# Kernel optimization log

Hardware: AMD Instinct MI355X
Metric: run time of the kernel (lower is better)

Reference implementation:

```python
"""Hybrid decoder layer with parallel head groups (Hymba-style integration).

Per layer (pre-RMSNorm residual sub-layers):
  1. token mixing: one combined input projection of RMSNorm(x) whose columns are
     partitioned between two head groups that read the same normalised input:
       - forgetting attention (FoX): 8 heads x 64, QK-norm, data-dependent
         forget-gate cumulative-sum logit bias, causal, swept in 128-query blocks
       - S5 diagonal state space: 512 channels in 32 groups of 16, each group
         driving one 64-dim complex-diagonal state (MIMO), ZOH discretisation,
         lax.associative_scan over positions, y = Re(C x) + D u, GELU then GLU
     each group output is RMS-normalised, concatenated, one output projection.
  2. cross-attention (4 heads x 256, QK-norm) into 256 memory tokens mem.
  3. gated MLP with a causal depthwise width-3 convolution on the gate branch
     before SiLU (ConvFFN / MixFFN style).
Inputs: x (BATCH, SEQ, D_MODEL), mem (BATCH, 256, D_MODEL), per-layer params
stacked on a leading DEPTH axis. Output: (BATCH, SEQ, D_MODEL).
"""
import math
import jax, jax.numpy as jnp
from jax import lax

D_MODEL = 1024
BATCH = 16
SEQ = 2048
DEPTH = 1

N_MEM = 256
FOX_WIDTH = D_MODEL // 2
HEAD_DIM = 64
N_FOX_HEADS = FOX_WIDTH // HEAD_DIM
Q_BLOCK = 128
S5_WIDTH = D_MODEL - FOX_WIDTH
S5_GROUP_CH = 16
S5_GROUPS = S5_WIDTH // S5_GROUP_CH
S5_STATE = 64
N_X_HEADS = 4
X_HEAD_DIM = D_MODEL // N_X_HEADS
D_FF = 128 * ((8 * D_MODEL // 3 + 127) // 128)
CONV_W = 3
IN_COLS = 3 * FOX_WIDTH + N_FOX_HEADS + S5_WIDTH
EPS = 1e-6


def _rms_norm(x, g):
    xf = x.astype(jnp.float32)
    y = xf * lax.rsqrt(jnp.mean(xf * xf, axis=-1, keepdims=True) + EPS)
    return (y * g.astype(jnp.float32)).astype(x.dtype)


def _fox_attention(q, k, v, log_f):
    """q, k, v: (B, H, L, Dh); log_f: (B, H, L) float32 log forget gates."""
    L = q.shape[2]
    c = jnp.cumsum(log_f, axis=-1)
    scale = HEAD_DIM ** -0.5
    outs = []
    for blk in range(L // Q_BLOCK):
        qs = blk * Q_BLOCK
        ke = qs + Q_BLOCK
        s = jnp.einsum('bhqd,bhkd->bhqk', q[:, :, qs:ke], k[:, :, :ke]).astype(jnp.float32) * scale
        s = s + c[:, :, qs:ke, None] - c[:, :, None, :ke]
        mask = jnp.arange(ke)[None, :] <= (qs + jnp.arange(Q_BLOCK))[:, None]
        s = jnp.where(mask, s, -jnp.inf)
        p = jax.nn.softmax(s, axis=-1).astype(v.dtype)
        outs.append(jnp.einsum('bhqk,bhkd->bhqd', p, v[:, :, :ke]))
    return jnp.concatenate(outs, axis=2)


def _cdiag_combine(left, right):
    """Associative combine for x_t = a_t * x_{t-1} + b_t with complex a, b as (re, im)."""
    a1r, a1i, b1r, b1i = left
    a2r, a2i, b2r, b2i = right
    ar = a2r * a1r - a2i * a1i
    ai = a2r * a1i + a2i * a1r
    br = a2r * b1r - a2i * b1i + b2r
    bi = a2r * b1i + a2i * b1r + b2i
    return (ar, ai, br, bi)


def _s5(u, a_re, a_im, log_dt, b_re, b_im, c_re, c_im, d):
    """u: (B, L, S5_WIDTH). Returns Re(C x_t) + D u_t, shape (B, L, S5_WIDTH), float32."""
    Bsz, L, _ = u.shape
    uf = u.astype(jnp.float32).reshape(Bsz, L, S5_GROUPS, S5_GROUP_CH)
    ar = a_re.astype(jnp.float32)
    ai = a_im.astype(jnp.float32)
    dt = jnp.exp(log_dt.astype(jnp.float32))[:, None]
    mag = jnp.exp(ar * dt)
    lb_r = mag * jnp.cos(ai * dt)
    lb_i = mag * jnp.sin(ai * dt)
    den = ar * ar + ai * ai
    nr = lb_r - 1.0
    coef_r = (nr * ar + lb_i * ai) / den
    coef_i = (lb_i * ar - nr * ai) / den
    br = b_re.astype(jnp.float32)
    bi = b_im.astype(jnp.float32)
    bb_r = coef_r[:, :, None] * br - coef_i[:, :, None] * bi
    bb_i = coef_r[:, :, None] * bi + coef_i[:, :, None] * br
    bu_r = jnp.einsum('blgc,gpc->lbgp', uf, bb_r)
    bu_i = jnp.einsum('blgc,gpc->lbgp', uf, bb_i)
    a_r = jnp.broadcast_to(lb_r[None, None], (L, 1, S5_GROUPS, S5_STATE))
    a_i = jnp.broadcast_to(lb_i[None, None], (L, 1, S5_GROUPS, S5_STATE))
    _, _, xr, xi = lax.associative_scan(_cdiag_combine, (a_r, a_i, bu_r, bu_i), axis=0)
    y = (jnp.einsum('lbgp,gcp->blgc', xr, c_re.astype(jnp.float32))
         - jnp.einsum('lbgp,gcp->blgc', xi, c_im.astype(jnp.float32))
         + d.astype(jnp.float32) * uf)
    return y.reshape(Bsz, L, S5_WIDTH)


def _causal_dwconv(a, w, b):
    """a: (B, L, C); w: (CONV_W, C), last tap multiplies the current position; b: (C,)."""
    L = a.shape[1]
    ap = jnp.pad(a, ((0, 0), (CONV_W - 1, 0), (0, 0)))
    out = b
    for i in range(CONV_W):
        out = out + w[i] * ap[:, i:i + L]
    return out


def setup_inputs(seed: int = 0) -> dict:
    key = jax.random.key(seed)
    ks = jax.random.split(key, 40)
    f32 = jnp.float32

    def nrm(k, shape, scale):
        return jax.random.normal(k, shape, f32) * scale

    def gain(k, shape):
        return 1.0 + 0.02 * jax.random.normal(k, shape, f32)

    Ld = DEPTH
    n_idx = jnp.arange(S5_STATE, dtype=f32)
    inp = {
        "x": jax.random.normal(ks[0], (BATCH, SEQ, D_MODEL), f32),
        "mem": jax.random.normal(ks[1], (BATCH, N_MEM, D_MODEL), f32),
        "norm_mix": gain(ks[2], (Ld, D_MODEL)),
        "w_in": nrm(ks[3], (Ld, D_MODEL, IN_COLS), D_MODEL ** -0.5),
        "fox_q_norm": gain(ks[4], (Ld, HEAD_DIM)),
        "fox_k_norm": gain(ks[5], (Ld, HEAD_DIM)),
        "fox_f_bias": 3.0 + 0.5 * jax.random.normal(ks[6], (Ld, N_FOX_HEADS), f32),
        "s5_a_re": -0.5 + 0.01 * jax.random.normal(ks[7], (Ld, S5_GROUPS, S5_STATE), f32),
        "s5_a_im": math.pi * n_idx[None, None, :] + 0.01 * jax.random.normal(ks[8], (Ld, S5_GROUPS, S5_STATE), f32),
        "s5_log_dt": jax.random.uniform(ks[9], (Ld, S5_GROUPS), f32, math.log(1e-3), math.log(1e-1)),
        "s5_b_re": nrm(ks[10], (Ld, S5_GROUPS, S5_STATE, S5_GROUP_CH), (2 * S5_GROUP_CH) ** -0.5),
        "s5_b_im": nrm(ks[11], (Ld, S5_GROUPS, S5_STATE, S5_GROUP_CH), (2 * S5_GROUP_CH) ** -0.5),
        "s5_c_re": nrm(ks[12], (Ld, S5_GROUPS, S5_GROUP_CH, S5_STATE), (2 * S5_STATE) ** -0.5),
        "s5_c_im": nrm(ks[13], (Ld, S5_GROUPS, S5_GROUP_CH, S5_STATE), (2 * S5_STATE) ** -0.5),
        "s5_d": nrm(ks[14], (Ld, S5_GROUPS, S5_GROUP_CH), 1.0),
        "s5_w_glu": nrm(ks[15], (Ld, S5_WIDTH, S5_WIDTH), S5_WIDTH ** -0.5),
        "s5_b_glu": nrm(ks[16], (Ld, S5_WIDTH), 0.02),
        "out_norm_fox": gain(ks[17], (Ld, FOX_WIDTH)),
        "out_norm_s5": gain(ks[18], (Ld, S5_WIDTH)),
        "w_out": nrm(ks[19], (Ld, D_MODEL, D_MODEL), D_MODEL ** -0.5),
        "norm_cross": gain(ks[20], (Ld, D_MODEL)),
        "norm_mem": gain(ks[21], (Ld, D_MODEL)),
        "w_xq": nrm(ks[22], (Ld, D_MODEL, D_MODEL), D_MODEL ** -0.5),
        "w_xkv": nrm(ks[23], (Ld, D_MODEL, 2 * D_MODEL), D_MODEL ** -0.5),
        "xq_norm": gain(ks[24], (Ld, X_HEAD_DIM)),
        "xk_norm": gain(ks[25], (Ld, X_HEAD_DIM)),
        "w_xo": nrm(ks[26], (Ld, D_MODEL, D_MODEL), D_MODEL ** -0.5),
        "norm_ffn": gain(ks[27], (Ld, D_MODEL)),
        "w_ffn_up": nrm(ks[28], (Ld, D_MODEL, 2 * D_FF), D_MODEL ** -0.5),
        "ffn_conv_w": nrm(ks[29], (Ld, CONV_W, D_FF), CONV_W ** -0.5),
        "ffn_conv_b": nrm(ks[30], (Ld, D_FF), 0.02),
        "w_ffn_down": nrm(ks[31], (Ld, D_FF, D_MODEL), D_FF ** -0.5),
    }
    return inp


def reference(x, mem, norm_mix, w_in, fox_q_norm, fox_k_norm, fox_f_bias,
              s5_a_re, s5_a_im, s5_log_dt, s5_b_re, s5_b_im, s5_c_re, s5_c_im,
              s5_d, s5_w_glu, s5_b_glu, out_norm_fox, out_norm_s5, w_out,
              norm_cross, norm_mem, w_xq, w_xkv, xq_norm, xk_norm, w_xo,
              norm_ffn, w_ffn_up, ffn_conv_w, ffn_conv_b, w_ffn_down):
    Bsz, L, _ = x.shape
    h = x
    for l in range(DEPTH):
        hn = _rms_norm(h, norm_mix[l])
        proj = hn @ w_in[l]
        q, k, v, f_logit, u = jnp.split(
            proj, [FOX_WIDTH, 2 * FOX_WIDTH, 3 * FOX_WIDTH, 3 * FOX_WIDTH + N_FOX_HEADS], axis=-1)
        q = _rms_norm(q.reshape(Bsz, L, N_FOX_HEADS, HEAD_DIM), fox_q_norm[l]).transpose(0, 2, 1, 3)
        k = _rms_norm(k.reshape(Bsz, L, N_FOX_HEADS, HEAD_DIM), fox_k_norm[l]).transpose(0, 2, 1, 3)
        v = v.reshape(Bsz, L, N_FOX_HEADS, HEAD_DIM).transpose(0, 2, 1, 3)
        log_f = jax.nn.log_sigmoid(f_logit.astype(jnp.float32) + fox_f_bias[l].astype(jnp.float32))
        fox = _fox_attention(q, k, v, log_f.transpose(0, 2, 1))
        fox = fox.transpose(0, 2, 1, 3).reshape(Bsz, L, FOX_WIDTH)

        y = _s5(u, s5_a_re[l], s5_a_im[l], s5_log_dt[l], s5_b_re[l], s5_b_im[l],
                s5_c_re[l], s5_c_im[l], s5_d[l])
        y = jax.nn.gelu(y)
        y = y * jax.nn.sigmoid(y @ s5_w_glu[l].astype(jnp.float32) + s5_b_glu[l].astype(jnp.float32))
        y = y.astype(h.dtype)

        mixed = jnp.concatenate([_rms_norm(fox, out_norm_fox[l]), _rms_norm(y, out_norm_s5[l])], axis=-1)
        h = h + mixed @ w_out[l]

        hn = _rms_norm(h, norm_cross[l])
        mn = _rms_norm(mem, norm_mem[l])
        xq = _rms_norm((hn @ w_xq[l]).reshape(Bsz, L, N_X_HEADS, X_HEAD_DIM), xq_norm[l])
        xk, xv = jnp.split(mn @ w_xkv[l], 2, axis=-1)
        xk = _rms_norm(xk.reshape(Bsz, N_MEM, N_X_HEADS, X_HEAD_DIM), xk_norm[l])
        xv = xv.reshape(Bsz, N_MEM, N_X_HEADS, X_HEAD_DIM)
        s = jnp.einsum('bqhd,bmhd->bhqm', xq, xk).astype(jnp.float32) * (X_HEAD_DIM ** -0.5)
        p = jax.nn.softmax(s, axis=-1).astype(xv.dtype)
        xo = jnp.einsum('bhqm,bmhd->bqhd', p, xv).reshape(Bsz, L, D_MODEL)
        h = h + xo @ w_xo[l]

        hn = _rms_norm(h, norm_ffn[l])
        gate, up = jnp.split(hn @ w_ffn_up[l], 2, axis=-1)
        gate = _causal_dwconv(gate, ffn_conv_w[l], ffn_conv_b[l])
        h = h + (jax.nn.silu(gate) * up) @ w_ffn_down[l]
    return h
```

## Files before the change

kernel.hip:

```cpp
#include <hip/hip_runtime.h>
#include <hip/hip_cooperative_groups.h>
#include <hip/hip_bf16.h>
#include <cstdio>
#include <cstdint>
#include <cmath>
namespace cg = cooperative_groups;

constexpr int BATCH = 16, SEQ = 2048, DM = 1024, T = BATCH * SEQ;
constexpr int NMEM = 256, TM = BATCH * NMEM;
constexpr int FOXW = 512, HD = 64, NFH = 8;
constexpr int S5W = 512, S5G = 32, S5C = 16, S5P = 64;
constexpr int NXH = 4, XHD = 256;
constexpr int DFF = 2816;
constexpr int INCOLS = 2056;
constexpr float EPS = 1e-6f;
constexpr int TC = 32, NCH = SEQ / TC;
constexpr int UGP = TC * 16 + 128;
constexpr float LOG2E = 1.4426950408889634f;
constexpr float C2Q = 0.125f * LOG2E;

#define LAS __attribute__((address_space(3)))
typedef unsigned short bf16_t;
typedef short bf16x8 __attribute__((ext_vector_type(8)));
typedef float f32x4 __attribute__((ext_vector_type(4)));
// ... 112 lines not shown
                    for (int n = 0; n < 2; ++n) acc[a][b][m][n] = (f32x4){0.f, 0.f, 0.f, 0.f};
        cur = nxt; cA = nA; cB = nB; ++ui;
        if (wr == 1) PG8_BAR;
    }
    PG8_WAIT_V(0);
    PG8_BAR;
#undef PG8_SA
#undef PG8_SB
#undef PG8_STAGE
#undef PG8_LDA
#undef PG8_LDB
#undef PG8_MMA
#undef PG8_WAIT_V
#undef PG8_WAIT_L
#undef PG8_BAR
#undef PG8_SCHED
}
}
using pg8::Unit;

enum OrderKind { OK_PLAIN = 0, OK_S5E, OK_S5Y, OK_XS, OK_XO };
template <int kind> struct GOrder {
    int nM, nN, nwg, G, c, lda, ldb;
    __device__ __forceinline__ void init(int nM_, int nN_, int G_, int c_, int lda_, int ldb_) { nM = nM_; nN = nN_; nwg = nM_ * nN_; G = G_; c = c_; lda = lda_; ldb = ldb_; }
    __device__ __forceinline__ bool next(int i, Unit& u) const {
        const long L = (long)i * G + c; if (L >= nwg) return false;
        const int l = (int)L;
        if constexpr (kind == OK_PLAIN) {
            int wgid = l; { const int q = nwg / 8, r = nwg % 8, xcd = wgid % 8, off = wgid / 8; wgid = (xcd < r ? xcd * (q + 1) : r * (q + 1) + (xcd - r) * q) + off; }
            const int nig = 8 * nN, gid = wgid / nig, fm = gid * 8, gsz = (nM - fm) < 8 ? (nM - fm) : 8;
            u.pm = fm + ((wgid % nig) % gsz); u.pn = (wgid % nig) / gsz;
            u.offA = (long)u.pm * 256 * lda * 2; u.offB = (long)u.pn * 256 * ldb * 2;
        } else if constexpr (kind == OK_S5E) {
            const int kq = l & 1, pmm = (l >> 1) & 3, gg = l >> 3;
            u.pm = gg * 4 + pmm; u.pn = kq;
            u.offA = ((long)u.pm * 256 * UGP + kq * 256) * 2; u.offB = ((long)gg * 256 * 512 + kq * 256) * 2;
        } else if constexpr (kind == OK_S5Y) {
            const int pn = l & 1, pmm = (l >> 1) & 3, gg = l >> 3;
            u.pm = gg * 4 + pmm; u.pn = pn;
            u.offA = (long)u.pm * 256 * UGP * 2; u.offB = ((long)gg * 512 + pn * 256) * UGP * 2;
        } else if constexpr (kind == OK_XS) {
            const int h = l & 3, pm = l >> 2, b = pm >> 3;
            u.pm = pm; u.pn = h;
            u.offA = ((long)pm * 256 * DM + h * 256) * 2; u.offB = ((long)b * 256 * DM + h * 256) * 2;
        } else {
            const int h = l & 3, pm = l >> 2, b = pm >> 3;
            u.pm = pm; u.pn = h;
            u.offA = ((long)pm * 256 * DM + h * 256) * 2; u.offB = ((long)h * 256 * TM + b * 256) * 2;
        }
        return true;
    }
};

enum EpiKind { EK_PROJ = 0, EK_MEMK, EK_MEMVT, EK_S5E, EK_S5Y, EK_GLU, EK_WOUT, EK_XQ, EK_XS, EK_XO, EK_WXO, EK_UP, EK_DOWN, EK_GATE, EK_UPACT };
    __device__ __forceinline__ u32x4 pack8(const f32x4 a, const f32x4 b) { u32x4 w; w.x = pk2(a[0], a[1]); w.y = pk2(a[2], a[3]); w.z = pk2(b[0], b[1]); w.w = pk2(b[2], b[3]); return w; }
    __device__ __forceinline__ float gelu_t(float y) { const float z = 0.7978845608028654f * (y + 0.044715f * y * y * y); const float e = __expf(2.f * z); const float th = 1.f - 2.f / (e + 1.f); return 0.5f * y * (1.f + th); }
    __device__ __forceinline__ float sigm(float z) { return 1.f / (1.f + __expf(-z)); }
    __device__ __forceinline__ float ssq8(const f32x4 a, const f32x4 b) { return (a[0] * a[0] + a[1] * a[1]) + (a[2] * a[2] + a[3] * a[3]) + (b[0] * b[0] + b[1] * b[1]) + (b[2] * b[2] + b[3] * b[3]); }

template <int kind> struct Epi {
    void* p0; void* p1; void* p2; void* p3; const void* c0; const void* c1; const void* c2;
    __device__ __forceinline__ void operator()(const f32x4 (&acc)[2][2][4][2], const Unit& u, int wr, int wc, int fr, int fq) const {
        const int rbase = u.pm * 256 + wr * 64 + fr;
        const int cl0 = wc * 32 + 8 * fq;
        switch (kind) {
        case EK_PROJ: {
            const int pn = u.pn;
            if (pn < 4) {
                const bool isq = pn < 2; bf16_t* dst = (bf16_t*)(isq ? p0 : p1); const float* gptr = (const float*)(isq ? c0 : c1); const float post = isq ? C2Q : 1.f;
                const int head = 4 * (pn & 1) + wc;
#pragma unroll
                for (int ai = 0; ai < 2; ++ai)
#pragma unroll
                    for (int m = 0; m < 4; ++m) {
                        float ss = ssq8(acc[ai][0][m][0], acc[ai][0][m][1]) + ssq8(acc[ai][1][m][0], acc[ai][1][m][1]);
                        ss = red_fq(ss);
                        const float sc = rsqrtf(ss * (1.f / 64.f) + EPS) * post;
                        const size_t row = (size_t)(rbase + ai * 128 + m * 16);
#pragma unroll
                        for (int bj = 0; bj < 2; ++bj)
                            *(u32x4*)(dst + row * 512 + head * 64 + 32 * bj + 8 * fq) = pack8(acc[ai][bj][m][0] * sc * *(const f32x4*)(gptr + 32 * bj + 8 * fq), acc[ai][bj][m][1] * sc * *(const f32x4*)(gptr + 32 * bj + 8 * fq + 4));
                    }
            } else if (pn < 6) {
                bf16_t* dst = (bf16_t*)p2;
#pragma unroll
                for (int ai = 0; ai < 2; ++ai)
#pragma unroll
                    for (int m = 0; m < 4; ++m) { const size_t row = (size_t)(rbase + ai * 128 + m * 16);
#pragma unroll
                        for (int bj = 0; bj < 2; ++bj) *(u32x4*)(dst + row * 512 + (pn - 4) * 256 + bj * 128 + cl0) = pack8(acc[ai][bj][m][0], acc[ai][bj][m][1]); }
            } else {
                bf16_t* dst = (bf16_t*)p3;
#pragma unroll
                for (int ai = 0; ai < 2; ++ai)
#pragma unroll
                    for (int m = 0; m < 4; ++m) { const int row = rbase + ai * 128 + m * 16; const int b = row >> 11, t = row & 2047, ch = t >> 5, s = t & 31;
#pragma unroll
                        for (int bj = 0; bj < 2; ++bj) { const int f = (pn - 6) * 256 + bj * 128 + cl0; const int gI = f >> 4, cc = f & 15;
                            *(u32x4*)(dst + ((size_t)(gI * 1024 + b * 64 + ch)) * UGP + s * 16 + cc) = pack8(acc[ai][bj][m][0], acc[ai][bj][m][1]); } }
            }
        } break;
        case EK_MEMK: {
            bf16_t* dst = (bf16_t*)p0; float* sq = (float*)p1;
#pragma unroll
            for (int ai = 0; ai < 2; ++ai)
#pragma unroll
                for (int m = 0; m < 4; ++m) { const size_t row = (size_t)(rbase + ai * 128 + m * 16);
                    float ss = ssq8(acc[ai][0][m][0], acc[ai][0][m][1]) + ssq8(acc[ai][1][m][0], acc[ai][1][m][1]);
                    ss = red_fq(ss);
                    if (fq == 0) sq[row * 16 + u.pn * 4 + wc] = ss;
#pragma unroll
                    for (int bj = 0; bj < 2; ++bj) *(u32x4*)(dst + row * DM + u.pn * 256 + bj * 128 + cl0) = pack8(acc[ai][bj][m][0], acc[ai][bj][m][1]); }
        } break;
        case EK_MEMVT: {
// ... 140 lines not shown
#pragma unroll
                    for (int bj = 0; bj < 2; ++bj) { const size_t off = row * DM + u.pn * 256 + bj * 128 + cl0;
                        const f32x4 a = acc[ai][bj][m][0] + *(const f32x4*)(out + off), c = acc[ai][bj][m][1] + *(const f32x4*)(out + off + 4);
                        *(f32x4*)(out + off) = a; *(f32x4*)(out + off + 4) = c; } }
        } break;
        case EK_GATE: {
            bf16_t* G = (bf16_t*)p0; const float* s2 = (const float*)c0;
#pragma unroll
            for (int ai = 0; ai < 2; ++ai)
#pragma unroll
                for (int m = 0; m < 4; ++m) { const size_t row = (size_t)(rbase + ai * 128 + m * 16);
                    const f32x4 t0 = *(const f32x4*)(s2 + row * 16), t1 = *(const f32x4*)(s2 + row * 16 + 4), t2 = *(const f32x4*)(s2 + row * 16 + 8), t3 = *(const f32x4*)(s2 + row * 16 + 12);
                    const float tot = ((t0[0] + t0[1]) + (t0[2] + t0[3])) + ((t1[0] + t1[1]) + (t1[2] + t1[3])) + ((t2[0] + t2[1]) + (t2[2] + t2[3])) + ((t3[0] + t3[1]) + (t3[2] + t3[3]));
                    const float rs = rsqrtf(tot * (1.f / DM) + EPS);
#pragma unroll
                    for (int bj = 0; bj < 2; ++bj) *(u32x4*)(G + row * DFF + u.pn * 256 + bj * 128 + cl0) = pack8(acc[ai][bj][m][0] * rs, acc[ai][bj][m][1] * rs); }
        } break;
        case EK_UPACT: {
            bf16_t* A = (bf16_t*)p0; const float* rs2 = (const float*)c0; const bf16_t* G = (const bf16_t*)c1; const float* cw = (const float*)c2; const float* cbv = (const float*)p1;
            u32x4 upk[2][4][2];
#pragma unroll
            for (int ai = 0; ai < 2; ++ai)
#pragma unroll
                for (int m = 0; m < 4; ++m) { const float rs = rs2[rbase + ai * 128 + m * 16];
#pragma unroll
                    for (int bj = 0; bj < 2; ++bj) upk[ai][m][bj] = pack8(acc[ai][bj][m][0] * rs, acc[ai][bj][m][1] * rs); }
            asm volatile("" ::: "memory");
#pragma unroll
            for (int bj = 0; bj < 2; ++bj) { const int j0 = u.pn * 256 + bj * 128 + cl0;
                float w0[8], w1[8], w2[8], bb[8];
#pragma unroll
                for (int i = 0; i < 2; ++i) { const f32x4 a0 = *(const f32x4*)(cw + j0 + 4 * i), a1 = *(const f32x4*)(cw + DFF + j0 + 4 * i), a2 = *(const f32x4*)(cw + 2 * DFF + j0 + 4 * i), a3 = *(const f32x4*)(cbv + j0 + 4 * i);
#pragma unroll
                    for (int q = 0; q < 4; ++q) { w0[4 * i + q] = a0[q]; w1[4 * i + q] = a1[q]; w2[4 * i + q] = a2[q]; bb[4 * i + q] = a3[q]; } }
#pragma unroll
                for (int ai = 0; ai < 2; ++ai)
#pragma unroll
                    for (int m = 0; m < 4; ++m) { const int row = rbase + ai * 128 + m * 16; const int ts = row & 2047; const size_t off = (size_t)row * DFF + j0;
                        const u32x4 g0 = *(const u32x4*)(G + off);
                        u32x4 g1 = *(const u32x4*)(G + off - (ts >= 1 ? DFF : 0));
                        u32x4 g2 = *(const u32x4*)(G + off - (ts >= 2 ? 2 * DFF : 0));
                        const unsigned k1 = ts >= 1 ? 0xffffffffu : 0u, k2 = ts >= 2 ? 0xffffffffu : 0u;
                        g1 = g1 & k1; g2 = g2 & k2;
                        const u32x4 uu = upk[ai][m][bj];
                        float r[8];
#pragma unroll
                        for (int q = 0; q < 4; ++q) { const unsigned a2 = g2[q], a1 = g1[q], a0 = g0[q], u0 = uu[q];
                            const float z0 = bb[2 * q] + w0[2 * q] * bflo(a2) + w1[2 * q] * bflo(a1) + w2[2 * q] * bflo(a0);
                            const float z1 = bb[2 * q + 1] + w0[2 * q + 1] * bfhi(a2) + w1[2 * q + 1] * bfhi(a1) + w2[2 * q + 1] * bfhi(a0);
                            r[2 * q] = z0 * sigm(z0) * bflo(u0); r[2 * q + 1] = z1 * sigm(z1) * bfhi(u0); }
                        u32x4 o; o.x = pk2(r[0], r[1]); o.y = pk2(r[2], r[3]); o.z = pk2(r[4], r[5]); o.w = pk2(r[6], r[7]);
                        *(u32x4*)(A + off) = o;
                        if ((m & 1) == 1) asm volatile("" ::: "memory"); } }
        } break;
        default: break;
        }
    }
};

namespace attn_body {
using bf16=__hip_bfloat16;
using s16x4=__attribute__((ext_vector_type(4)))short;
using f32x16=__attribute__((ext_vector_type(16)))float;
constexpr int NHEAD=NFH,D=64,ADM=NHEAD*D;
constexpr int NW=8,QBLK=32,QB=QBLK*NW,KVBLK=64,NQB=SEQ/QB;
__device__ __forceinline__ int crow(int r,int hi){return (r&3)+8*(r>>2)+4*hi;}
#define SBAR() __builtin_amdgcn_sched_barrier(0)
__device__ __forceinline__ void cmask(f32x16&p0,f32x16&p1,int jb,int qrel,int hi){
  const float NEG=-INFINITY; int kb=64*jb+4*hi;
  #pragma unroll
  for(int r=0;r<16;++r){int kv=kb+(r&3)+8*(r>>2); if(kv>qrel)p0[r]=NEG; if(kv+32>qrel)p1[r]=NEG;}
}
constexpr int NSLOT=3, SLOTB=8192;
constexpr int LDS_K=0, LDS_V=NSLOT*SLOTB, LDS_WS=2*NSLOT*SLOTB, LDS_OST=LDS_WS+NW*64*4, LDS_BYTES=LDS_OST+NW*4096;
constexpr int LDS_BIAS=86016;
__device__ __forceinline__ void glds16(const void*gsrc,unsigned lds_dst){unsigned keep;
  asm volatile("s_mov_b32 %0, m0\n\ts_mov_b32 m0, %2\n\ts_nop 0\n\tglobal_load_lds_dwordx4 %1, off\n\ts_mov_b32 m0, %0":"=&s"(keep):"v"(gsrc),"s"(lds_dst):"memory");}
__device__ __forceinline__ float max3f(float a,float b,float c){float r;asm("v_max3_f32 %0, %1, %2, %3":"=v"(r):"v"(a),"v"(b),"v"(c));return r;}
__device__ __forceinline__ float max2f(float a,float b){float r;asm("v_max_f32_e32 %0, %1, %2":"=v"(r):"v"(a),"v"(b));return r;}
__device__ __forceinline__ float fadd_s(float a,float b){float r;asm("v_add_f32_e32 %0, %1, %2":"=v"(r):"v"(a),"v"(b));return r;}
__device__ __forceinline__ float fsub_s(float a,float b){float r;asm("v_sub_f32_e32 %0, %1, %2":"=v"(r):"v"(a),"v"(b));return r;}
typedef float f32x2_t __attribute__((ext_vector_type(2))); typedef __bf16 bf16x2_t __attribute__((ext_vector_type(2)));
__device__ __forceinline__ unsigned cvtpk_s(float lo,float hi){f32x2_t v={lo,hi};bf16x2_t b=__builtin_convertvector(v,bf16x2_t);return __builtin_bit_cast(unsigned,b);}
#define WAIT_BAR(N) asm volatile("s_waitcnt vmcnt(" #N ") lgkmcnt(0)\n\ts_barrier":::"memory")

__device__ __forceinline__ void qkt(f32x16&p0,f32x16&p1,const char*Kslot,const bf16x8*qr,const f32x16&negm,int r32,int hi){
  const char*kb=Kslot+hi*1024+r32*16;
  #pragma unroll
  for(int d0=0;d0<4;++d0){
    const bf16x8 b0=*reinterpret_cast<const bf16x8*>(kb+d0*2048);
    const bf16x8 b1=*reinterpret_cast<const bf16x8*>(kb+d0*2048+512);
    if(d0==0){p0=__builtin_amdgcn_mfma_f32_32x32x16_bf16(b0,qr[0],negm,0,0,0);p1=__builtin_amdgcn_mfma_f32_32x32x16_bf16(b1,qr[0],negm,0,0,0);}
    else{p0=__builtin_amdgcn_mfma_f32_32x32x16_bf16(b0,qr[d0],p0,0,0,0);p1=__builtin_amdgcn_mfma_f32_32x32x16_bf16(b1,qr[d0],p1,0,0,0);}}
}
typedef __attribute__((address_space(3))) const char* lds_cptr;
typedef short v4i16_t __attribute__((ext_vector_type(4)));
__device__ __forceinline__ void kload8(bf16x8*kf,lds_cptr kp){
  kf[0]=*(const __attribute__((address_space(3))) bf16x8*)(kp);      kf[1]=*(const __attribute__((address_space(3))) bf16x8*)(kp+512);
  kf[2]=*(const __attribute__((address_space(3))) bf16x8*)(kp+2048); kf[3]=*(const __attribute__((address_space(3))) bf16x8*)(kp+2560);
  kf[4]=*(const __attribute__((address_space(3))) bf16x8*)(kp+4096); kf[5]=*(const __attribute__((address_space(3))) bf16x8*)(kp+4608);
  kf[6]=*(const __attribute__((address_space(3))) bf16x8*)(kp+6144); kf[7]=*(const __attribute__((address_space(3))) bf16x8*)(kp+6656);
}
__device__ __forceinline__ void kload2(bf16x8*kf,lds_cptr kp,int j){ kf[2*j]=*(const __attribute__((address_space(3))) bf16x8*)(kp+j*2048); kf[2*j+1]=*(const __attribute__((address_space(3))) bf16x8*)(kp+j*2048+512); }
__device__ __forceinline__ s16x4 vtr(lds_cptr p){ return __builtin_bit_cast(s16x4,__builtin_amdgcn_ds_read_tr16_b64_v4i16((__attribute__((address_space(3))) v4i16_t*)p)); }
__device__ __forceinline__ float rowmax(const f32x16&p0,const f32x16&p1){
  float a=max3f(p0[0],p0[1],p1[0]),b=max3f(p0[2],p0[3],p1[1]);a=max3f(a,p1[2],p1[3]);
// ... 165 lines not shown
      if(ch==0)SSQ[(rowbase+q0+wid*QBLK+row)*NHEAD+h]=s; } }
  asm volatile("s_waitcnt lgkmcnt(0)\n\ts_barrier":::"memory");
  #undef DMA_K
  #undef DMA_V
  #undef CMASK
  #undef START
  #undef RESC
  #undef ROT
}
#undef SBAR
#undef WAIT_BAR
}

constexpr int RING_BYTES = 131072;
constexpr int LDS_TOTAL = 147456;
struct Args { const float* in[32]; float* out; unsigned char* ws; };
typedef const float* const __attribute__((address_space(4)))* InTab;
enum In { I_X = 0, I_MEM, I_NORM_MIX, I_W_IN, I_FQN, I_FKN, I_FBIAS, I_ARE, I_AIM, I_LOGDT, I_BRE, I_BIM, I_CRE, I_CIM, I_D, I_WGLU, I_BGLU, I_ONF, I_ONS, I_WOUT,
          I_NCROSS, I_NMEM, I_WXQ, I_WXKV, I_XQN, I_XKN, I_WXO, I_NFFN, I_WUP, I_CONVW, I_CONVB, I_WDN };

struct TJob { const float* W; int ldw, col0, ncols, K; const float* kg; const float* kg2; bf16_t* WT; int mapid, rowoff, items; };
__device__ __forceinline__ int tmap(int mapid, int n, int rowoff) {
    if (mapid == 1) { const int part = n >> 9, f = n & 511, head = f >> 6, d = f & 63; return 512 * part + 256 * (head >> 2) + 128 * (d >> 5) + 32 * (head & 3) + (d & 31); }
    if (mapid == 2) { const int isup = n >= DFF ? 1 : 0; const int j = n - isup * DFF; return 256 * (j >> 7) + 128 * isup + (j & 127); }
    return rowoff + n;
}
__device__ __forceinline__ void transpose_item(const TJob& J, LAS float* scr, int item, int lane) {
    const int nblk = J.ncols / 32, kb = item / nblk, nb = item % nblk, k0 = 64 * kb, n0 = 32 * nb;
#pragma unroll 16
    for (int i = 0; i < 32; ++i) { const int kk = 2 * i + (lane >> 5); float w = J.W[(size_t)(k0 + kk) * J.ldw + J.col0 + n0 + (lane & 31)];
        if (J.kg) { const int k = k0 + kk; w *= (J.kg2 && k >= 512) ? J.kg2[k - 512] : J.kg[k]; }
        scr[kk * 33 + (lane & 31)] = w; }
    asm volatile("s_waitcnt lgkmcnt(0)" ::: "memory");
    const int c = lane & 7;
#pragma unroll
    for (int j = 0; j < 4; ++j) { const int n = (lane >> 3) + 8 * j; const LAS float* s = scr + (8 * c) * 33 + n;
        u32x4 o; o.x = pk2(s[0 * 33], s[1 * 33]); o.y = pk2(s[2 * 33], s[3 * 33]); o.z = pk2(s[4 * 33], s[5 * 33]); o.w = pk2(s[6 * 33], s[7 * 33]);
        *(u32x4*)(J.WT + (size_t)tmap(J.mapid, n0 + n, J.rowoff) * J.K + k0 + 8 * c) = o; }
    asm volatile("s_waitcnt lgkmcnt(0)" ::: "memory");
}
constexpr int NTJ = 11;
__device__ __forceinline__ void get_tjob(InTab in, unsigned char* ws, int j, TJob& J) {
    J.kg = nullptr; J.kg2 = nullptr; J.mapid = 0; J.rowoff = 0; J.col0 = 0;
    switch (j) {
    case 0: J.W = in[I_W_IN]; J.ldw = INCOLS; J.col0 = 0; J.ncols = 1024; J.K = 1024; J.WT = (bf16_t*)(ws + WS_WIN); J.mapid = 1; break;
    case 1: J.W = in[I_W_IN]; J.ldw = INCOLS; J.col0 = 1024; J.ncols = 512; J.K = 1024; J.WT = (bf16_t*)(ws + WS_WIN); J.rowoff = 1024; break;
    case 2: J.W = in[I_W_IN]; J.ldw = INCOLS; J.col0 = 1544; J.ncols = 512; J.K = 1024; J.WT = (bf16_t*)(ws + WS_WIN); J.rowoff = 1536; break;
    case 3: J.W = in[I_WGLU]; J.ldw = 512; J.ncols = 512; J.K = 512; J.WT = (bf16_t*)(ws + WS_WGLU); break;
    case 4: J.W = in[I_WOUT]; J.ldw = 1024; J.ncols = 1024; J.K = 1024; J.WT = (bf16_t*)(ws + WS_WOUT); J.kg = in[I_ONF]; J.kg2 = in[I_ONS]; break;
    case 5: J.W = in[I_WXQ]; J.ldw = 1024; J.ncols = 1024; J.K = 1024; J.WT = (bf16_t*)(ws + WS_WXQ); J.kg = in[I_NCROSS]; break;
    case 6: J.W = in[I_WXKV]; J.ldw = 2048; J.col0 = 0; J.ncols = 1024; J.K = 1024; J.WT = (bf16_t*)(ws + WS_WXK); break;
    case 7: J.W = in[I_WXKV]; J.ldw = 2048; J.col0 = 1024; J.ncols = 1024; J.K = 1024; J.WT = (bf16_t*)(ws + WS_WXV); break;
    case 8: J.W = in[I_WXO]; J.ldw = 1024; J.ncols = 1024; J.K = 1024; J.WT = (bf16_t*)(ws + WS_WXO); break;
    case 9: J.W = in[I_WUP]; J.ldw = 2 * DFF; J.ncols = 2 * DFF; J.K = 1024; J.WT = (bf16_t*)(ws + WS_WUP); J.kg = in[I_NFFN]; break;
    default: J.W = in[I_WDN]; J.ldw = 1024; J.ncols = 1024; J.K = DFF; J.WT = (bf16_t*)(ws + WS_WDN); break;
    }
    J.items = (J.K / 64) * (J.ncols / 32);
}

__device__ __forceinline__ void rms_row(const float* xrow, const float* gain, bf16_t* orow, int lane, f32x4 (&v)[4]) {
    const f32x4* xr = (const f32x4*)xrow + lane; float s = 0.f;
#pragma unroll
    for (int j = 0; j < 4; ++j) { v[j] = xr[64 * j]; s += (v[j][0] * v[j][0] + v[j][1] * v[j][1]) + (v[j][2] * v[j][2] + v[j][3] * v[j][3]); }
    const float rs = rsqrtf(wave_sum(s) * (1.f / DM) + EPS);
    u32x2* o8 = (u32x2*)orow + lane;
#pragma unroll
    for (int j = 0; j < 4; ++j) { v[j] = v[j] * rs * ((const f32x4*)gain)[64 * j + lane]; u32x2 w; w.x = pk2(v[j][0], v[j][1]); w.y = pk2(v[j][2], v[j][3]); o8[64 * j] = w; }
}

__device__ __forceinline__ void cpow(float ar, float ai, float dt, float e, float& r, float& i) {
    const float mag = __expf(ar * dt * e);
    float rev = ai * dt * e * 0.15915494309189535f; rev -= rintf(rev);
    const float ang = rev * 6.283185307179586f;
    r = mag * cosf(ang); i = mag * sinf(ang);
}

__device__ __forceinline__ void s5_prep_task(InTab in, unsigned char* ws, int g, int tt, LAS float* L, int tid) {
    LAS float* pwA = L; LAS float* pwB = L + 128; LAS float* pwC = L + 256; LAS float* cf = L + 384; LAS float* bb = L + 512; LAS float* cc = L + 512 + 2048;
    const float dt = __expf(in[I_LOGDT][g]);
    if (tid < 64) { const int p = tid; const float ar = in[I_ARE][g * 64 + p], ai = in[I_AIM][g * 64 + p];
        float r, i; cpow(ar, ai, dt, (float)tt, r, i); pwA[2 * p] = r; pwA[2 * p + 1] = i;
        cpow(ar, ai, dt, (float)(tt + 1), r, i); pwB[2 * p] = r; pwB[2 * p + 1] = i;
        cpow(ar, ai, dt, (float)(TC - 1 - tt), r, i); pwC[2 * p] = r; pwC[2 * p + 1] = i;
        float lr, li; cpow(ar, ai, dt, 1.f, lr, li);
        const float den = ar * ar + ai * ai, nr = lr - 1.f;
        cf[2 * p] = (nr * ar + li * ai) / den; cf[2 * p + 1] = (li * ar - nr * ai) / den;
        if (tt == 0) { cpow(ar, ai, dt, (float)TC, r, i); float* lb = (float*)(ws + WS_LB32); lb[(g * 64 + p) * 2] = r; lb[(g * 64 + p) * 2 + 1] = i; } }
    for (int idx = tid; idx < 1024; idx += 512) { cc[2 * idx] = in[I_CRE][g * 1024 + idx]; cc[2 * idx + 1] = in[I_CIM][g * 1024 + idx]; }
    __syncthreads();
    for (int idx = tid; idx < 1024; idx += 512) { const int p = idx >> 4; const float br = in[I_BRE][g * 1024 + idx], bi = in[I_BIM][g * 1024 + idx], cr = cf[2 * p], ci = cf[2 * p + 1];
        bb[2 * idx] = cr * br - ci * bi; bb[2 * idx + 1] = cr * bi + ci * br; }
    __syncthreads();
    if (tid < 256) {
        const int c = tid >> 4, cp = tid & 15; float s = 0.f;
        for (int p = 0; p < 64; ++p) { const float pr = pwA[2 * p], pi = pwA[2 * p + 1], br = bb[2 * (p * 16 + cp)], bi = bb[2 * (p * 16 + cp) + 1];
            const float mr = pr * br - pi * bi, mi = pr * bi + pi * br; s += cc[2 * (c * 64 + p)] * mr - cc[2 * (c * 64 + p) + 1] * mi; }
        if (tt == 0 && c == cp) s += in[I_D][g * 16 + c];
        ((float*)(ws + WS_KTAB))[((g * TC + tt) * 16 + c) * 16 + cp] = s;
    } else {
        const int u = tid - 256;
        bf16_t* bty = (bf16_t*)(ws + WS_BTY) + (size_t)g * 512 * UGP; bf16_t* bte = (bf16_t*)(ws + WS_BTE) + (size_t)g * 256 * 512;
        for (int idx = u; idx < 1024; idx += 256) { const int c = idx >> 6, p = idx & 63;
            const float cr = cc[2 * idx], ci = cc[2 * idx + 1], pr = pwB[2 * p], pi = pwB[2 * p + 1];
            const float zr = cr * pr - ci * pi, zi = cr * pi + ci * pr;
            *(unsigned*)(bty + (size_t)(tt * 16 + c) * UGP + 512 + 2 * p) = pk2(zr, -zi); }
        for (int idx = u; idx < 1024; idx += 256) { const int p = idx >> 4, cp = idx & 15;
            const float pr = pwC[2 * p], pi = pwC[2 * p + 1], br = bb[2 * idx], bi = bb[2 * idx + 1];
// ... 263 lines not shown
                u32x4 of, oy;
                of.x = pk2(bflo(f.x) * rf, bfhi(f.x) * rf); of.y = pk2(bflo(f.y) * rf, bfhi(f.y) * rf); of.z = pk2(bflo(f.z) * rf, bfhi(f.z) * rf); of.w = pk2(bflo(f.w) * rf, bfhi(f.w) * rf);
                oy.x = pk2(bflo(y.x) * ry, bfhi(y.x) * ry); oy.y = pk2(bflo(y.y) * ry, bfhi(y.y) * ry); oy.z = pk2(bflo(y.z) * ry, bfhi(y.z) * ry); oy.w = pk2(bflo(y.w) * ry, bfhi(y.w) * ry);
                if (m + NGW < T) NRM_LOAD(m + NGW);
                *(u32x4*)(mx + (size_t)m * DM + lane * 8) = of; *(u32x4*)(mx + (size_t)m * DM + 512 + lane * 8) = oy; }
#undef NRM_LOAD
        }
        SYNC(10);
    }
    if (ON(11)) {
        KA
        pg8::Gemm g{WSB(WS_MIXN), WSB(WS_WOUT), DM, DM, DM}; GOrder<OK_PLAIN> S; S.init(T / 256, 4, G, bx, DM, DM);
        Epi<EK_WOUT> E{out, ws + WS_H1B, ws + WS_SSQ1, nullptr, in[I_X], nullptr, nullptr};
        pg8::gemm_phase(L, g, S, E);
        SYNC(11);
    }
    if (ON(12)) {
        KA
        IDS
        const float* sk = (const float*)(ws + WS_SSQK); float* sck = (float*)(ws + WS_SCK);
        for (int idx = gt; idx < TM * 4; idx += NGT) { const int key = idx >> 2, h = idx & 3; const f32x4 q = *(const f32x4*)(sk + (size_t)key * 16 + h * 4);
            sck[(size_t)h * TM + key] = rsqrtf(((q[0] + q[1]) + (q[2] + q[3])) * (1.f / 256.f) + EPS); }
        pg8::Gemm g{WSB(WS_H1B), WSB(WS_WXQ), DM, DM, DM}; GOrder<OK_PLAIN> S; S.init(T / 256, 4, G, bx, DM, DM);
        Epi<EK_XQ> E{ws + WS_QST, ws + WS_SSQQ, nullptr, nullptr, in[I_XQN], in[I_XKN], nullptr};
        pg8::gemm_phase(L, g, S, E);
        SYNC(12);
    }
    if (ON(13)) {
        KA
        pg8::Gemm g{WSB(WS_QST), WSB(WS_KST), DM, DM, 256}; GOrder<OK_XS> S; S.init(512, 1, G, bx, DM, DM);
        Epi<EK_XS> E{ws + WS_P, ws + WS_PSUM, nullptr, nullptr, ws + WS_SSQ1, ws + WS_SSQQ, ws + WS_SCK};
        pg8::gemm_phase(L, g, S, E);
        SYNC(13);
    }
    if (ON(14)) {
        KA
        pg8::Gemm g{WSB(WS_P), WSB(WS_VT), DM, TM, 256}; GOrder<OK_XO> S; S.init(512, 1, G, bx, DM, TM);
        Epi<EK_XO> E{ws + WS_XO, nullptr, nullptr, nullptr, ws + WS_PSUM, nullptr, nullptr};
        pg8::gemm_phase(L, g, S, E);
        SYNC(14);
    }
    if (ON(15)) {
        KA
        pg8::Gemm g{WSB(WS_XO), WSB(WS_WXO), DM, DM, DM}; GOrder<OK_PLAIN> S; S.init(T / 256, 4, G, bx, DM, DM);
        Epi<EK_WXO> E{out, ws + WS_H2B, ws + WS_SSQ2, nullptr, out, nullptr, nullptr};
        pg8::gemm_phase(L, g, S, E);
        SYNC(15);
    }
    if (ON(16)) {
        KA
        { IDS
          const float* s2 = (const float*)(ws + WS_SSQ2); float* r2 = (float*)(ws + WS_RS2);
          for (int row = gt; row < T; row += NGT) { const f32x4 t0 = *(const f32x4*)(s2 + (size_t)row * 16), t1 = *(const f32x4*)(s2 + (size_t)row * 16 + 4), t2 = *(const f32x4*)(s2 + (size_t)row * 16 + 8), t3 = *(const f32x4*)(s2 + (size_t)row * 16 + 12);
              r2[row] = rsqrtf((((t0[0] + t0[1]) + (t0[2] + t0[3])) + ((t1[0] + t1[1]) + (t1[2] + t1[3])) + ((t2[0] + t2[1]) + (t2[2] + t2[3])) + ((t3[0] + t3[1]) + (t3[2] + t3[3]))) * (1.f / DM) + EPS); } }
        pg8::Gemm g{WSB(WS_H2B), WSB(WS_WUP), DM, DM, DM}; GOrder<OK_PLAIN> S; S.init(T / 256, 11, G, bx, DM, DM);
        Epi<EK_GATE> E{ws + WS_G, nullptr, nullptr, nullptr, ws + WS_SSQ2, nullptr, nullptr};
        pg8::gemm_phase(L, g, S, E);
        SYNC(16);
    }
    if (ON(17)) {
        KA
        pg8::Gemm g{WSB(WS_H2B), WSB(WS_WUP) + (size_t)DFF * DM, DM, DM, DM}; GOrder<OK_PLAIN> S; S.init(T / 256, 11, G, bx, DM, DM);
        Epi<EK_UPACT> E{ws + WS_U, (void*)in[I_CONVB], nullptr, nullptr, ws + WS_RS2, ws + WS_G, in[I_CONVW]};
        pg8::gemm_phase(L, g, S, E);
        SYNC(17);
    }
    if (ON(18)) {
        KA
        pg8::Gemm g{WSB(WS_U), WSB(WS_WDN), DFF, DFF, DFF}; GOrder<OK_PLAIN> S; S.init(T / 256, 4, G, bx, DFF, DFF);
        Epi<EK_DOWN> E{out, nullptr, nullptr, nullptr, nullptr, nullptr, nullptr};
        pg8::gemm_phase(L, g, S, E);
    }
}

extern "C" void kernel_launch(void* const* d_in, const int* in_sizes, int n_in, void* d_out, int out_size, void* d_ws, size_t ws_size, hipStream_t stream) {
    static int grid = 0;
    if (grid == 0) {
        if (n_in != 32 || out_size != T * DM || ws_size < WS_END) { fprintf(stderr, "kernel_launch: unexpected shapes (n_in %d out %d ws %zu)\n", n_in, out_size, ws_size); grid = -1; return; }
        int dev = 0, cus = 0, per_cu = 0;
        (void)hipGetDevice(&dev); (void)hipDeviceGetAttribute(&cus, hipDeviceAttributeMultiprocessorCount, dev);
        if (hipFuncSetAttribute((const void*)fox_s5_mega, hipFuncAttributeMaxDynamicSharedMemorySize, LDS_TOTAL) != hipSuccess) { fprintf(stderr, "kernel_launch: hipFuncSetAttribute failed\n"); grid = -1; return; }
        if (hipOccupancyMaxActiveBlocksPerMultiprocessor(&per_cu, (const void*)fox_s5_mega, 512, LDS_TOTAL) != hipSuccess || per_cu < 1) { fprintf(stderr, "kernel_launch: occupancy query says %d\n", per_cu); per_cu = 1; }
        (void)hipGetLastError();
        grid = cus;
        if (grid > cus * per_cu) grid = cus * per_cu;
    }
    if (grid < 0) return;
    if (hipMemsetAsync(d_ws, 0, 65536, stream) != hipSuccess) { fprintf(stderr, "kernel_launch: memset of the barrier words failed\n"); return; }
    Args a{};
    for (int i = 0; i < 32; ++i) a.in[i] = (const float*)d_in[i];
    a.out = (float*)d_out; a.ws = (unsigned char*)d_ws;
    void* args[] = {&a};
    hipError_t e = hipLaunchCooperativeKernel((const void*)fox_s5_mega, dim3(grid), dim3(512), args, LDS_TOTAL, stream);
    if (e != hipSuccess) fprintf(stderr, "cooperative launch failed: %s (grid %d)\n", hipGetErrorString(e), grid);
}
```

Measured before the change: 1.601 ms.

## Fuse gate and up FFN GEMMs with in-register causal conv epilogue

The gate and up projections now run as one GEMM phase over interleaved weight columns (new transpose map), with the causal width-3 depthwise conv computed in the epilogue. The conv uses DPP lane rotations for neighbouring rows and LDS for rows that cross wave boundaries. Tile-boundary rows that need a neighbouring tile are written to fp32 halo buffers and patched by a small elementwise phase afterwards. This removes the bf16 gate round trip through global memory and a separate GEMM phase. In exchange it adds an extra grid sync, an LDS barrier inside the epilogue, and row/lane mapping assumptions that must line up with the MFMA layout.

```diff
diff --git a/kernel.hip b/kernel.hip
--- a/kernel.hip
+++ b/kernel.hip
@@ -188,14 +188,14 @@
     }
 };
 
-enum EpiKind { EK_PROJ = 0, EK_MEMK, EK_MEMVT, EK_S5E, EK_S5Y, EK_GLU, EK_WOUT, EK_XQ, EK_XS, EK_XO, EK_WXO, EK_UP, EK_DOWN, EK_GATE, EK_UPACT };
+enum EpiKind { EK_PROJ = 0, EK_MEMK, EK_MEMVT, EK_S5E, EK_S5Y, EK_GLU, EK_WOUT, EK_XQ, EK_XS, EK_XO, EK_WXO, EK_UP, EK_DOWN, EK_GATE, EK_UPACT, EK_UPC };
     __device__ __forceinline__ u32x4 pack8(const f32x4 a, const f32x4 b) { u32x4 w; w.x = pk2(a[0], a[1]); w.y = pk2(a[2], a[3]); w.z = pk2(b[0], b[1]); w.w = pk2(b[2], b[3]); return w; }
     __device__ __forceinline__ float gelu_t(float y) { const float z = 0.7978845608028654f * (y + 0.044715f * y * y * y); const float e = __expf(2.f * z); const float th = 1.f - 2.f / (e + 1.f); return 0.5f * y * (1.f + th); }
     __device__ __forceinline__ float sigm(float z) { return 1.f / (1.f + __expf(-z)); }
     __device__ __forceinline__ float ssq8(const f32x4 a, const f32x4 b) { return (a[0] * a[0] + a[1] * a[1]) + (a[2] * a[2] + a[3] * a[3]) + (b[0] * b[0] + b[1] * b[1]) + (b[2] * b[2] + b[3] * b[3]); }
 
 template <int kind> struct Epi {
-    void* p0; void* p1; void* p2; void* p3; const void* c0; const void* c1; const void* c2;
+    void* p0; void* p1; void* p2; void* p3; const void* c0; const void* c1; const void* c2; LAS float* hx;
     __device__ __forceinline__ void operator()(const f32x4 (&acc)[2][2][4][2], const Unit& u, int wr, int wc, int fr, int fq) const {
         const int rbase = u.pm * 256 + wr * 64 + fr;
         const int cl0 = wc * 32 + 8 * fq;
@@ -442,6 +442,55 @@
                         u32x4 o; o.x = pk2(r[0], r[1]); o.y = pk2(r[2], r[3]); o.z = pk2(r[4], r[5]); o.w = pk2(r[6], r[7]);
                         *(u32x4*)(A + off) = o;
                         if ((m & 1) == 1) asm volatile("" ::: "memory"); } }
+        } break;
+        case EK_UPC: {
+            bf16_t* A = (bf16_t*)p0; float* GHF = (float*)p1; float* GHL = (float*)p2; float* UH = (float*)p3; const float* s2 = (const float*)c0; const float* cw = (const float*)c1; const float* cbv = (const float*)c2;
+            const int j0 = u.pn * 128 + cl0;
+            float rsv[2][4];
+#pragma unroll
+            for (int ai = 0; ai < 2; ++ai)
+#pragma unroll
+                for (int m = 0; m < 4; ++m) rsv[ai][m] = s2[rbase + ai * 128 + m * 16];
+            if (fr >= 14) {
+#pragma unroll
+                for (int ai = 0; ai < 2; ++ai) { const f32x4 g0 = acc[ai][0][3][0] * rsv[ai][3], g1 = acc[ai][0][3][1] * rsv[ai][3];
+                    LAS float* hp = hx + ((ai * 2 + wr) * 2 + (fr - 14)) * 128 + cl0; *(LAS f32x4*)hp = g0; *(LAS f32x4*)(hp + 4) = g1;
+                    if (ai == 1 && wr == 1) { float* gp = GHL + ((size_t)u.pm * 2 + (fr - 14)) * DFF + j0; *(f32x4*)gp = g0; *(f32x4*)(gp + 4) = g1; } } }
+            if (wr == 0 && fr < 2) {
+                const float rs = rsv[0][0]; float* gp = GHF + ((size_t)u.pm * 2 + fr) * DFF + j0; float* up = UH + ((size_t)u.pm * 2 + fr) * DFF + j0;
+                *(f32x4*)gp = acc[0][0][0][0] * rs; *(f32x4*)(gp + 4) = acc[0][0][0][1] * rs; *(f32x4*)up = acc[0][1][0][0] * rs; *(f32x4*)(up + 4) = acc[0][1][0][1] * rs; }
+            asm volatile("s_waitcnt lgkmcnt(0)" ::: "memory"); __builtin_amdgcn_s_barrier(); asm volatile("" ::: "memory");
+            float w0[8], w1[8], w2[8], bb[8];
+#pragma unroll
+            for (int i = 0; i < 2; ++i) { const f32x4 a0 = *(const f32x4*)(cw + j0 + 4 * i), a1 = *(const f32x4*)(cw + DFF + j0 + 4 * i), a2 = *(const f32x4*)(cw + 2 * DFF + j0 + 4 * i), a3 = *(const f32x4*)(cbv + j0 + 4 * i);
+#pragma unroll
+                for (int q = 0; q < 4; ++q) { w0[4 * i + q] = a0[q]; w1[4 * i + q] = a1[q]; w2[4 * i + q] = a2[q]; bb[4 * i + q] = a3[q]; } }
+#define ROR1(x) __builtin_bit_cast(float, __builtin_amdgcn_update_dpp(0, __builtin_bit_cast(int, (x)), 0x121, 0xF, 0xF, false))
+#define ROR2(x) __builtin_bit_cast(float, __builtin_amdgcn_update_dpp(0, __builtin_bit_cast(int, (x)), 0x122, 0xF, 0xF, false))
+#pragma unroll
+            for (int ai = 0; ai < 2; ++ai) {
+                const int grp = ai * 2 + wr;
+                float p1v[8], p2v[8];
+                { f32x4 h1a = (f32x4){0.f, 0.f, 0.f, 0.f}, h1b = h1a, h2a = h1a, h2b = h1a;
+                  if (grp > 0) { const LAS float* hp = hx + ((grp - 1) * 2) * 128 + cl0; h2a = *(const LAS f32x4*)hp; h2b = *(const LAS f32x4*)(hp + 4); h1a = *(const LAS f32x4*)(hp + 128); h1b = *(const LAS f32x4*)(hp + 132); }
+#pragma unroll
+                  for (int i = 0; i < 4; ++i) { p1v[i] = h1a[i]; p1v[4 + i] = h1b[i]; p2v[i] = (fr == 0) ? h2a[i] : h1a[i]; p2v[4 + i] = (fr == 0) ? h2b[i] : h1b[i]; } }
+#pragma unroll
+                for (int m = 0; m < 4; ++m) { const float rs = rsv[ai][m]; const size_t row = (size_t)(rbase + ai * 128 + m * 16);
+                    float gs[8], r[8];
+#pragma unroll
+                    for (int i = 0; i < 4; ++i) { gs[i] = acc[ai][0][m][0][i] * rs; gs[4 + i] = acc[ai][0][m][1][i] * rs; }
+#pragma unroll
+                    for (int i = 0; i < 8; ++i) { const float c1v = ROR1(gs[i]), c2v = ROR2(gs[i]);
+                        const float g1 = (fr == 0) ? p1v[i] : c1v, g2 = (fr < 2) ? p2v[i] : c2v;
+                        p1v[i] = c1v; p2v[i] = c2v;
+                        const float z = bb[i] + w0[i] * g2 + w1[i] * g1 + w2[i] * gs[i];
+                        const float uv = (i < 4 ? acc[ai][1][m][0][i & 3] : acc[ai][1][m][1][i & 3]) * rs;
+                        r[i] = z * sigm(z) * uv; }
+                    u32x4 o; o.x = pk2(r[0], r[1]); o.y = pk2(r[2], r[3]); o.z = pk2(r[4], r[5]); o.w = pk2(r[6], r[7]);
+                    if (!(grp == 0 && m == 0 && fr < 2)) *(u32x4*)(A + row * DFF + j0) = o; } }
+#undef ROR1
+#undef ROR2
         } break;
         default: break;
         }
@@ -713,7 +762,7 @@
     case 6: J.W = in[I_WXKV]; J.ldw = 2048; J.col0 = 0; J.ncols = 1024; J.K = 1024; J.WT = (bf16_t*)(ws + WS_WXK); break;
     case 7: J.W = in[I_WXKV]; J.ldw = 2048; J.col0 = 1024; J.ncols = 1024; J.K = 1024; J.WT = (bf16_t*)(ws + WS_WXV); break;
     case 8: J.W = in[I_WXO]; J.ldw = 1024; J.ncols = 1024; J.K = 1024; J.WT = (bf16_t*)(ws + WS_WXO); break;
-    case 9: J.W = in[I_WUP]; J.ldw = 2 * DFF; J.ncols = 2 * DFF; J.K = 1024; J.WT = (bf16_t*)(ws + WS_WUP); J.kg = in[I_NFFN]; break;
+    case 9: J.W = in[I_WUP]; J.ldw = 2 * DFF; J.ncols = 2 * DFF; J.K = 1024; J.WT = (bf16_t*)(ws + WS_WUP); J.kg = in[I_NFFN]; J.mapid = 2; break;
     default: J.W = in[I_WDN]; J.ldw = 1024; J.ncols = 1024; J.K = DFF; J.WT = (bf16_t*)(ws + WS_WDN); break;
     }
     J.items = (J.K / 64) * (J.ncols / 32);
@@ -1083,17 +1132,24 @@
         { IDS
           const float* s2 = (const float*)(ws + WS_SSQ2); float* r2 = (float*)(ws + WS_RS2);
           for (int row = gt; row < T; row += NGT) { const f32x4 t0 = *(const f32x4*)(s2 + (size_t)row * 16), t1 = *(const f32x4*)(s2 + (size_t)row * 16 + 4), t2 = *(const f32x4*)(s2 + (size_t)row * 16 + 8), t3 = *(const f32x4*)(s2 + (size_t)row * 16 + 12);
-              r2[row] = rsqrtf((((t0[0] + t0[1]) + (t0[2] + t0[3])) + ((t1[0] + t1[1]) + (t1[2] + t1[3])) + ((t2[0] + t2[1]) + (t2[2] + t2[3])) + ((t3[0] + t3[1]) + (t3[2] + t3[3]))) * (1.f / DM) + EPS); } }
-        pg8::Gemm g{WSB(WS_H2B), WSB(WS_WUP), DM, DM, DM}; GOrder<OK_PLAIN> S; S.init(T / 256, 11, G, bx, DM, DM);
-        Epi<EK_GATE> E{ws + WS_G, nullptr, nullptr, nullptr, ws + WS_SSQ2, nullptr, nullptr};
+              r2[row] = rsqrtf((((t0[0] + t0[1]) + (t0[2] + t0[3])) + ((t1[0] + t1[1]) + (t1[2] + t1[3])) + ((t2[0] + t2[1]) + (t2[2] + t2[3])) + ((t3[0] + t3[1]) + (t3[2] + t3[3]))) * (1.f / DM) + EPS); }
+          SYNC(15); }
+        pg8::Gemm g{WSB(WS_H2B), WSB(WS_WUP), DM, DM, DM}; GOrder<OK_PLAIN> S; S.init(T / 256, 22, G, bx, DM, DM);
+        Epi<EK_UPC> E{ws + WS_U, ws + WS_G, ws + WS_G + 4 * MiB, ws + WS_G + 8 * MiB, ws + WS_RS2, in[I_CONVW], in[I_CONVB], (LAS float*)(L + RING_BYTES + 1024)};
         pg8::gemm_phase(L, g, S, E);
         SYNC(16);
     }
     if (ON(17)) {
         KA
-        pg8::Gemm g{WSB(WS_H2B), WSB(WS_WUP) + (size_t)DFF * DM, DM, DM, DM}; GOrder<OK_PLAIN> S; S.init(T / 256, 11, G, bx, DM, DM);
-        Epi<EK_UPACT> E{ws + WS_U, (void*)in[I_CONVB], nullptr, nullptr, ws + WS_RS2, ws + WS_G, in[I_CONVW]};
-        pg8::gemm_phase(L, g, S, E);
+        IDS
+        const float* GHF = (const float*)(ws + WS_G); const float* GHL = (const float*)(ws + WS_G + 4 * MiB); const float* UH = (const float*)(ws + WS_G + 8 * MiB);
+        const float* cw = in[I_CONVW]; const float* cbv = in[I_CONVB]; bf16_t* A = (bf16_t*)(ws + WS_U);
+        for (int idx = gt; idx < (T / 256) * 2 * DFF; idx += NGT) { const int j = idx % DFF, pi = idx / DFF, i = pi & 1, pm = pi >> 1; const bool first = (pm & 7) == 0;
+            const float g0 = GHF[(size_t)pi * DFF + j];
+            const float gl1 = first ? 0.f : GHL[((size_t)(pm - 1) * 2 + 1) * DFF + j], gl0 = first ? 0.f : GHL[((size_t)(pm - 1) * 2) * DFF + j];
+            const float g1 = i ? GHF[(size_t)(pm * 2) * DFF + j] : gl1, g2 = i ? gl1 : gl0;
+            const float z = cbv[j] + cw[j] * g2 + cw[DFF + j] * g1 + cw[2 * DFF + j] * g0;
+            A[(size_t)(pm * 256 + i) * DFF + j] = (bf16_t)f2bf(z * sigm(z) * UH[(size_t)pi * DFF + j]); }
         SYNC(17);
     }
     if (ON(18)) {
```

New measurement: 1.515 ms. -5.4%, faster.
